# Performance work log

Hardware: AMD Instinct MI355X
Metric: run time of the kernel (lower is better)

The kernel has to match this reference:

```python
import math
import numpy as np
import jax, jax.numpy as jnp
from jax import lax

D_MODEL = 1024
BATCH = 16
SEQ = 256
DEPTH = 2
DEC_BATCH = 2
DEC_SEQ = 1024
PAST_LEN = 512

GRID_W = 64
Q_BLOCK = 128
EPS = 1e-6
ROPE_BASE = 10000.0

MLA_HEADS = 8
MLA_Q_RANK = 256
MLA_KV_RANK = 128
MLA_NOPE = 64
MLA_ROPE = 32
MLA_V = 64
MLA_QK = MLA_NOPE + MLA_ROPE
RET_HEADS = 4
RET_DK = 64
RET_DV = 128
RET_CHUNK = 64
DIFF_HEADS = 4
DIFF_DH = 64
DIFF_W = DIFF_HEADS * 2 * DIFF_DH
RWKV_HEADS = 8
RWKV_HS = 64
RWKV_W = RWKV_HEADS * RWKV_HS
RWKV_W_LORA = 64
RWKV_A_LORA = 64
RWKV_G_LORA = 128
D_FF = 2816

EVEN_SIZES = (MLA_Q_RANK, MLA_KV_RANK, MLA_ROPE, RET_HEADS * RET_DK, RET_HEADS * RET_DK, RET_HEADS * RET_DV, RET_HEADS * RET_DV)
EVEN_IN = sum(EVEN_SIZES)
RWKV_SIZES = (RWKV_W, RWKV_W, RWKV_W, RWKV_W_LORA, RWKV_W_LORA, RWKV_A_LORA, RWKV_A_LORA, RWKV_G_LORA)
RWKV_IN = sum(RWKV_SIZES)
ODD_SIZES = (DIFF_W, DIFF_W, DIFF_W, RWKV_IN)
ODD_IN = sum(ODD_SIZES)


def rms_norm(x, g):
    xf = x.astype(jnp.float32)
    y = xf * lax.rsqrt(jnp.mean(jnp.square(xf), axis=-1, keepdims=True) + EPS)
    return (y * g.astype(jnp.float32)).astype(x.dtype)


def split_cols(x, sizes):
    idx = np.cumsum(sizes)[:-1].tolist()
    return jnp.split(x, idx, axis=-1)


def modulation(cond, ada_w, ada_b):
    m = (jax.nn.silu(cond) @ ada_w + ada_b)[:, None, :]
    return jnp.split(m, 6, axis=-1)


def axial_rope(row, col, rot_dim):
    n_freq = rot_dim // 4
    inv = ROPE_BASE ** (-jnp.arange(n_freq, dtype=jnp.float32) / n_freq)
    ang = jnp.concatenate([row.astype(jnp.float32)[:, None] * inv, col.astype(jnp.float32)[:, None] * inv], -1)
    return jnp.cos(ang), jnp.sin(ang)


def apply_rope(x, cos, sin):
    shape = (x.shape[1],) + (1,) * (x.ndim - 3) + (cos.shape[-1],)
    cos, sin = cos.reshape(shape), sin.reshape(shape)
    xf = x.astype(jnp.float32)
    x1, x2 = xf[..., 0::2], xf[..., 1::2]
    out = jnp.stack([x1 * cos - x2 * sin, x1 * sin + x2 * cos], -1).reshape(x.shape)
    return out.astype(x.dtype)


def rope_tail(x, cos, sin):
    r = 2 * cos.shape[-1]
    return jnp.concatenate([x[..., :-r], apply_rope(x[..., -r:], cos, sin)], -1)


def centred_neighbours(x):
    xp = jnp.pad(x, ((0, 0), (1, 1), (0, 0)))
    return 0.5 * (xp[:, :-2] + xp[:, 2:])


def dwconv3(x, w, b):
    xp = jnp.pad(x, ((0, 0), (1, 1), (0, 0)))
    return xp[:, :-2] * w[0] + x * w[1] + xp[:, 2:] * w[2] + b


def attend_blocks(q, k, v):
    b, nq, h, dq = q.shape
    nb = nq // Q_BLOCK
    scale = dq ** -0.5
    qb = jnp.moveaxis(q.reshape(b, nb, Q_BLOCK, h, dq), 1, 0)

    def one_block(qi):
        s = jnp.einsum('bqhd,bkhd->bhqk', qi, k).astype(jnp.float32) * scale
        p = jax.nn.softmax(s, axis=-1).astype(v.dtype)
        return jnp.einsum('bhqk,bkhe->bqhe', p, v)

    o = lax.map(one_block, qb)
    return jnp.moveaxis(o, 0, 1).reshape(b, nq, h, v.shape[-1])


def diff_attend_blocks(q, k, v, lam):
    b, nq, h, _, d = q.shape
    nb = nq // Q_BLOCK
    scale = d ** -0.5
    qb = jnp.moveaxis(q.reshape(b, nb, Q_BLOCK, h, 2, d), 1, 0)

    def one_block(qi):
        s = jnp.einsum('bqhcd,bkhcd->bchqk', qi, k).astype(jnp.float32) * scale
        p = jax.nn.softmax(s, axis=-1)
        w = (p[:, 0] - lam * p[:, 1]).astype(v.dtype)
        return jnp.einsum('bhqk,bkhe->bqhe', w, v)

    o = lax.map(one_block, qb)
    return jnp.moveaxis(o, 0, 1).reshape(b, nq, h, v.shape[-1])


def retention_chunks(q, k, v, log_g, s0):
    b, n, h, _ = q.shape
    dv = v.shape[-1]
    nc = n // RET_CHUNK

    def chunks(t):
        return jnp.moveaxis(t.astype(jnp.float32).reshape(b, nc, RET_CHUNK, h, t.shape[-1]), 1, 0)

    pos = jnp.arange(RET_CHUNK, dtype=jnp.float32)
    diff = pos[:, None] - pos[None, :]
    intra = jnp.where(diff >= 0, jnp.exp(log_g[:, None, None] * jnp.maximum(diff, 0.0)), 0.0)
    q_dec = jnp.exp(log_g[None, :] * (pos[:, None] + 1.0))
    k_dec = jnp.exp(log_g[None, :] * (RET_CHUNK - 1.0 - pos[:, None]))
    c_dec = jnp.exp(log_g * RET_CHUNK)

    def step(state, inp):
        qc, kc, vc = inp
        scores = jnp.einsum('bihd,bjhd->bhij', qc, kc) * intra
        o = jnp.einsum('bhij,bjhe->bihe', scores, vc) + jnp.einsum('bihd,bhde->bihe', qc * q_dec[:, :, None], state)
        state = state * c_dec[:, None, None] + jnp.einsum('bjhd,bjhe->bhde', kc * k_dec[:, :, None], vc)
        return state, o

    state, o = lax.scan(step, s0.astype(jnp.float32), (chunks(q), chunks(k), chunks(v)))
    return jnp.moveaxis(o, 0, 1).reshape(b, n, h, dv), state


def retention_bidir(q, k, v, decay_logit, s0f, s0b):
    log_g = -jax.nn.softplus(-decay_logit.astype(jnp.float32))
    o_f, s_f = retention_chunks(q, k, v, log_g[0], s0f)
    o_b, s_b = retention_chunks(q[:, ::-1], k[:, ::-1], v[:, ::-1], log_g[1], s0b)
    return o_f + o_b[:, ::-1], s_f, s_b


def rwkv7_scan(r, decay, k, v, kk, a, s0):
    def step(state, inp):
        r_t, w_t, k_t, v_t, kk_t, a_t = inp
        sa = jnp.einsum('bhvk,bhk->bhv', state, kk_t)
        state = (state * w_t[:, :, None, :] - sa[..., None] * (kk_t * a_t)[:, :, None, :]
                 + v_t[..., None] * k_t[:, :, None, :])
        return state, jnp.einsum('bhvk,bhk->bhv', state, r_t)

    xs = tuple(jnp.moveaxis(t, 1, 0) for t in (r, decay, k, v, kk, a))
    state, y = lax.scan(step, s0.astype(jnp.float32), xs)
    return jnp.moveaxis(y, 0, 1), state


def rwkv_inputs(p, mu, w0, w_up, a0, a_up, g_up, k_k, k_a):
    b, n, _ = p.shape
    p = p + (centred_neighbours(p) - p) * mu
    r, k, v, wdf, wdb, adf, adb, gd = split_cols(p, RWKV_SIZES)
    hs = (b, n, RWKV_HEADS, RWKV_HS)
    r, k, v = (t.astype(jnp.float32).reshape(hs) for t in (r, k, v))
    kk = k * k_k.reshape(RWKV_HEADS, RWKV_HS)
    kk = kk * lax.rsqrt(jnp.sum(kk * kk, axis=-1, keepdims=True) + EPS)
    g = jax.nn.sigmoid(gd) @ g_up
    dirs = []
    for d, (wd, ad) in enumerate(((wdf, adf), (wdb, adb))):
        pre = (w0[d] + jnp.tanh(wd) @ w_up[d]).astype(jnp.float32)
        decay = jnp.exp(-jnp.exp(-jax.nn.softplus(-pre) - 0.5)).reshape(hs)
        a = jax.nn.sigmoid((a0[d] + ad @ a_up[d]).astype(jnp.float32)).reshape(hs)
        k_d = k * (1.0 + (a - 1.0) * k_a.reshape(RWKV_HEADS, RWKV_HS))
        dirs.append((decay, a, k_d))
    return r, v, kk, g, dirs


def rwkv_mix(rw, s0f, s0b, r_k, gn):
    r, v, kk, g, dirs = rw
    (w_f, a_f, k_f), (w_b, a_b, k_b) = dirs
    b, n = r.shape[:2]
    y_f, s_f = rwkv7_scan(r, w_f, k_f, v, kk, a_f, s0f)
    y_b, s_b = rwkv7_scan(r[:, ::-1], w_b[:, ::-1], k_b[:, ::-1], v[:, ::-1], kk[:, ::-1], a_b[:, ::-1], s0b)
    y = rms_norm(y_f + y_b[:, ::-1], gn.reshape(RWKV_HEADS, RWKV_HS))
    bonus = (jnp.sum(r * k_f * r_k, -1, keepdims=True) + jnp.sum(r * k_b * r_k, -1, keepdims=True)) * v
    return (y + bonus).reshape(b, n, RWKV_W) * g, s_f, s_b


def mla_keys_values(ckv, krope, w_ukv, kn):
    b, n, _ = ckv.shape
    kv = (ckv @ w_ukv).reshape(b, n, MLA_HEADS, MLA_NOPE + MLA_V)
    k_nope, v = kv[..., :MLA_NOPE], kv[..., MLA_NOPE:]
    k_rope = jnp.broadcast_to(krope[:, :, None, :], (b, n, MLA_HEADS, MLA_ROPE))
    return rms_norm(jnp.concatenate([k_nope, k_rope], -1), kn), v


def even_inputs(h, pe):
    w_in, q_norm, kv_norm, w_uq, w_ukv, qn, kn = pe[:7]
    b, n, _ = h.shape
    cq, ckv, krope, rq, rk, rv, rg = split_cols(h @ w_in, EVEN_SIZES)
    q = rms_norm((rms_norm(cq, q_norm) @ w_uq).reshape(b, n, MLA_HEADS, MLA_QK), qn)
    ckv = rms_norm(ckv, kv_norm)
    k, v = mla_keys_values(ckv, krope, w_ukv, kn)
    rq = rq.reshape(b, n, RET_HEADS, RET_DK)
    rk = rk.reshape(b, n, RET_HEADS, RET_DK) * (RET_DK ** -0.5)
    rv = rv.reshape(b, n, RET_HEADS, RET_DV)
    return q, k, v, ckv, krope, rq, rk, rv, rg


def even_output(mla_o, ret_o, rg, ret_gn, dtype):
    b, n = mla_o.shape[:2]
    ret = jax.nn.silu(rg) * rms_norm(ret_o, ret_gn.reshape(RET_HEADS, RET_DV)).reshape(b, n, -1)
    return jnp.concatenate([mla_o.reshape(b, n, -1).astype(dtype), ret.astype(dtype)], -1)


def even_context(h, pe):
    q, k, v, ckv, krope, rq, rk, rv, rg = even_inputs(h, pe)
    mla_o = attend_blocks(q, k, v)
    s0 = jnp.zeros((h.shape[0], RET_HEADS, RET_DK, RET_DV), jnp.float32)
    ret_o, s_f, s_b = retention_bidir(rq, rk, rv, pe[7], s0, s0)
    out = even_output(mla_o, ret_o, rg, pe[8], h.dtype)
    return out, ckv, krope, jnp.stack([s_f, s_b], 1).astype(h.dtype)


def even_latent(h, ckv_c, krope_c, st, pe, cos, sin):
    q, k, v, _, _, rq, rk, rv, rg = even_inputs(h, pe)
    q, k = rope_tail(q, cos, sin), rope_tail(k, cos, sin)
    k_c, v_c = mla_keys_values(ckv_c, krope_c, pe[4], pe[6])
    mla_o = attend_blocks(q, jnp.concatenate([k, k_c], 1), jnp.concatenate([v, v_c], 1))
    ret_o, _, _ = retention_bidir(rq, rk, rv, pe[7], st[:, 0], st[:, 1])
    return even_output(mla_o, ret_o, rg, pe[8], h.dtype)


def odd_inputs(h, po):
    w_in, qn, kn = po[:3]
    b, n, _ = h.shape
    dq, dk, dv, p = split_cols(h @ w_in, ODD_SIZES)
    q = rms_norm(dq.reshape(b, n, DIFF_HEADS, 2, DIFF_DH), qn)
    k = rms_norm(dk.reshape(b, n, DIFF_HEADS, 2, DIFF_DH), kn)
    v = dv.reshape(b, n, DIFF_HEADS, 2 * DIFF_DH)
    rw = rwkv_inputs(p, *po[5:13])
# ... rest of the reference not shown
```

## Files before the change

kernel.hip:

```cpp
#include <hip/hip_runtime.h>
#include <cstdio>
#include <cstdint>

#define LAS __attribute__((address_space(3)))
typedef unsigned short bf16_t;
typedef short bf16x8 __attribute__((ext_vector_type(8)));
typedef short bf16x4 __attribute__((ext_vector_type(4)));
typedef float f32x4 __attribute__((ext_vector_type(4)));
typedef float f32x2 __attribute__((ext_vector_type(2)));
typedef unsigned u32x2 __attribute__((ext_vector_type(2)));
typedef unsigned u32x4 __attribute__((ext_vector_type(4)));

#define REP_MASK 0u
#define ATT_REP 0
#define SCAN_REP 0
#ifndef CHUNKED_SCAN
#define CHUNKED_SCAN 1
#endif
#ifndef ONE_LAUNCH
#define ONE_LAUNCH 1
#endif

constexpr int NTHREADS = 512;
constexpr int LDS_BYTES = 144 * 1024;
// ... 98 lines not shown
    const float a = RDLANE(v, 0) + RDLANE(v, 16), b = RDLANE(v, 32) + RDLANE(v, 48);
    return lane < 32 ? a : b;
}
__device__ __forceinline__ float sigmoidf_(float x) { return 1.0f / (1.0f + __expf(-x)); }
__device__ __forceinline__ float siluf_(float x) { return x * sigmoidf_(x); }
__device__ __forceinline__ float tanhf_(float x) { return 1.0f - 2.0f / (__expf(2.0f * x) + 1.0f); }
__device__ __forceinline__ int cond_of(int row) { return row < NCTX ? 0 : 1 + ((row - NCTX) >> 10); }

#define XB_TMO      128
#define XB_XCNT(j)  (256  + 64 * (j))
#define XB_XSUB(j)  (1280 + 64 * (j))
#define XB_XGEN(j)  (2304 + 64 * (j))
#define XB_TOP      3328
#define XB_TOPGEN   3392
#define XCD_BAR_WORDS 3456
#define XB_SPIN_CAP (1u << 20)
__device__ __forceinline__ unsigned xb_ld(unsigned* p) { return __hip_atomic_load(p, __ATOMIC_RELAXED, __HIP_MEMORY_SCOPE_AGENT); }
__device__ __forceinline__ unsigned xb_add(unsigned* p, unsigned v) { return __hip_atomic_fetch_add(p, v, __ATOMIC_RELAXED, __HIP_MEMORY_SCOPE_AGENT); }
__device__ __forceinline__ unsigned xb_xcc_id() { return (unsigned)__builtin_amdgcn_s_getreg((3 << 11) | 20) & 0xFu; }
#define XB_SPIN(cond, bar) do { unsigned _sp = 0; while (cond) { __builtin_amdgcn_s_sleep(1); \
    if ((++_sp & 255u) == 0u) { if (xb_ld(&(bar)[XB_TMO])) break; if (_sp > XB_SPIN_CAP) { atomicAdd(&(bar)[XB_TMO], 1u); break; } } } } while (0)
struct XcdBarrier { unsigned* bar; unsigned x; volatile LAS unsigned* st; };
__device__ __forceinline__ XcdBarrier xcd_barrier_post(unsigned* bar, volatile LAS unsigned* st) {
    XcdBarrier b; b.bar = bar; b.x = xb_xcc_id(); b.st = st;
    if (threadIdx.x == 0) (void)xb_add(&bar[XB_XCNT(b.x)], 1u);
    return b;
}
__device__ __forceinline__ void xcd_barrier_complete(unsigned* bar, unsigned x, unsigned& nloc, unsigned& nx) {
    const unsigned G = gridDim.x * gridDim.y * gridDim.z;
    unsigned sum, cnt, mine, sp = 0u;
// ... 129 lines not shown
                    for (int n = 0; n < 2; ++n) acc[m][n] = __builtin_amdgcn_mfma_f32_16x16x32_bf16(Bf[n][k], Af[m][k], acc[m][n], 0, 0, 0);
            asm volatile("s_waitcnt lgkmcnt(0)" ::: "memory");
            __builtin_amdgcn_s_barrier(); asm volatile("" ::: "memory");
            b = b == 2 ? 0 : b + 1; bn = bn == 2 ? 0 : bn + 1;
        }
#pragma unroll
        for (int m = 0; m < 4; ++m)
#pragma unroll
            for (int n = 0; n < 2; ++n) E(pm * 128 + wr * 64 + m * 16 + fr, pn * 128 + wc * 32 + n * 16 + 4 * fq, acc[m][n]);
    }
#undef GS_STAGE
}

constexpr int HTB = 128 * 64 * 2;
struct BigDesc { const bf16_t* A; const bf16_t* Bt; int lda, ldb, nM, nN, nKS, Ksp; };
struct BUnit { int pm, pn, ks; };
__device__ __forceinline__ bool big_next(const BigDesc& g, int i, int G, int c, BUnit& u) {
    const int nNp = g.nN * g.nKS, nwg = g.nM * nNp;
    const long L = (long)i * G + c; if (L >= nwg) return false;
    int wgid = (int)L; { const int q = nwg / 8, r = nwg % 8, xcd = wgid % 8, off = wgid / 8; wgid = (xcd < r ? xcd * (q + 1) : r * (q + 1) + (xcd - r) * q) + off; }
    const int nig = 8 * nNp, gid = wgid / nig, fm = gid * 8, gsz = (g.nM - fm) < 8 ? (g.nM - fm) : 8;
    u.pm = fm + ((wgid % nig) % gsz); const int pnp = (wgid % nig) / gsz; u.pn = pnp / g.nKS; u.ks = pnp % g.nKS; return true;
}
__device__ __forceinline__ int perm32(int rho) { const int n = rho >> 4, i = rho & 15; return 8 * (i >> 2) + 4 * n + (i & 3); }
template <bool PERM, class Epi>
__device__ __forceinline__ void gemm_big(const Frame& F, const BigDesc g, const Epi& E) {
    LAS unsigned char* lds = F.lds;
    const int tid = F.tid, wid = F.wave, lane = F.lane, wr = wid >> 2, wc = wid & 3, fr = lane & 15, fq = lane >> 4;
    const int nt = g.Ksp / 64;
    unsigned voffA[2], voffB[2];
#pragma unroll
    for (int i = 0; i < 2; ++i) { int R, C; stage_rc(tid * 16 + i * 8192, R, C); const int Rb = PERM ? ((R & ~31) + perm32(R & 31)) : R; voffA[i] = (unsigned)(R * g.lda + C) * 2u; voffB[i] = (unsigned)(Rb * g.ldb + C) * 2u; }
    const size_t kstep = (size_t)(64 * 2);
    const size_t hstepA = (size_t)128 * g.lda * 2, hstepB = (size_t)128 * g.ldb * 2;
    const unsigned ldsw = (unsigned)wid * 1024u;
    const int aoff = lds_byte(wr * 64 + fr, fq * 8), boff = lds_byte(wc * 32 + fr, fq * 8);
#define PG8_SA(b, h) (((b) * 2 + (h)) * HTB)
#define PG8_SB(b, h) ((4 + (b) * 2 + (h)) * HTB)
#define PG8_STAGE(bufoff, gbase, voff) do { _Pragma("unroll") for (int _i = 0; _i < 2; ++_i) \
        __builtin_amdgcn_global_load_lds((const unsigned*)((const char*)(gbase) + (voff)[_i]), (LAS unsigned*)(lds + (bufoff) + ldsw + _i * 8192), 16, 0, 0); } while (0)
#define PG8_LDA(dst, b, h) do { _Pragma("unroll") for (int m = 0; m < 4; ++m) _Pragma("unroll") for (int k = 0; k < 2; ++k) dst[m][k] = *(const LAS bf16x8*)(lds + PG8_SA(b, h) + aoff + m * 2048 + k * 1024); } while (0)
#define PG8_LDB(dst, b, h) do { _Pragma("unroll") for (int n = 0; n < 2; ++n) _Pragma("unroll") for (int k = 0; k < 2; ++k) dst[n][k] = *(const LAS bf16x8*)(lds + PG8_SB(b, h) + boff + n * 2048 + k * 1024); } while (0)
#define PG8_MMA(ai, bj, At, Bt) do { __builtin_amdgcn_s_setprio(1); _Pragma("unroll") for (int m = 0; m < 4; ++m) _Pragma("unroll") for (int n = 0; n < 2; ++n) _Pragma("unroll") for (int k = 0; k < 2; ++k) \
        acc[ai][bj][m][n] = __builtin_amdgcn_mfma_f32_16x16x32_bf16(Bt[n][k], At[m][k], acc[ai][bj][m][n], 0, 0, 0); __builtin_amdgcn_s_setprio(0); } while (0)
#define PG8_WAIT_V(n) asm volatile("s_waitcnt vmcnt(" #n ")" ::: "memory")
#define PG8_WAIT_L(n) asm volatile("s_waitcnt lgkmcnt(" #n ")" ::: "memory")
#define PG8_BAR __builtin_amdgcn_s_barrier()
#define PG8_SCHED __builtin_amdgcn_sched_barrier(0)
#define PG8_UA(u) ((const char*)g.A + (size_t)(u).pm * 2 * hstepA + (size_t)(u).ks * g.Ksp * 2)
#define PG8_UB(u) ((const char*)g.Bt + (size_t)(u).pn * 2 * hstepB + (size_t)(u).ks * g.Ksp * 2)
    BUnit cur, nxt; int ui = 0;
    if (!big_next(g, 0, F.G, F.bid, cur)) return;
    f32x4 acc[2][2][4][2];
#pragma unroll
    for (int a = 0; a < 2; ++a)
#pragma unroll
        for (int b = 0; b < 2; ++b)
#pragma unroll
            for (int m = 0; m < 4; ++m)
#pragma unroll
                for (int n = 0; n < 2; ++n) acc[a][b][m][n] = (f32x4){0.f, 0.f, 0.f, 0.f};
    bf16x8 At[4][2], B0[2][2], B1[2][2];
    const char* cA = PG8_UA(cur); const char* cB = PG8_UB(cur);
    PG8_STAGE(PG8_SB(0, 0), cB, voffB); PG8_STAGE(PG8_SB(0, 1), cB + hstepB, voffB); PG8_STAGE(PG8_SA(0, 0), cA, voffA); PG8_STAGE(PG8_SA(0, 1), cA + hstepA, voffA);
    if (wr == 1) PG8_BAR;
    PG8_WAIT_V(2); PG8_BAR;
    PG8_STAGE(PG8_SB(1, 0), cB + kstep, voffB); PG8_STAGE(PG8_SA(1, 0), cA + kstep, voffA); PG8_STAGE(PG8_SB(1, 1), cB + hstepB + kstep, voffB);
    PG8_WAIT_V(6); PG8_BAR;
    for (;;) {
        const bool has_next = big_next(g, ui + 1, F.G, F.bid, nxt);
        const char* nA = has_next ? PG8_UA(nxt) : cA; const char* nB = has_next ? PG8_UB(nxt) : cB;
        for (int t = 0; t < nt; t += 2) {
            const bool last = (t == nt - 2);
            const char* a1 = cA + (size_t)(t + 1) * kstep;
            const char* a2 = last ? nA : cA + (size_t)(t + 2) * kstep; const char* b2 = last ? nB : cB + (size_t)(t + 2) * kstep;
            const char* a3 = a2 + kstep; const char* b3 = b2 + kstep;
            PG8_LDB(B0, 0, 0); PG8_LDB(B1, 0, 1); PG8_SCHED; PG8_LDA(At, 0, 0); PG8_STAGE(PG8_SA(1, 1), a1 + hstepA, voffA);
            PG8_WAIT_V(8); PG8_WAIT_L(0); PG8_BAR; PG8_MMA(0, 0, At, B0); PG8_MMA(0, 1, At, B1); PG8_BAR; PG8_SCHED;
            PG8_LDA(At, 0, 1); PG8_STAGE(PG8_SB(0, 0), b2, voffB); PG8_STAGE(PG8_SB(0, 1), b2 + hstepB, voffB); PG8_STAGE(PG8_SA(0, 0), a2, voffA);
            PG8_WAIT_V(8); PG8_WAIT_L(0); PG8_BAR; PG8_MMA(1, 0, At, B0); PG8_MMA(1, 1, At, B1); PG8_BAR; PG8_SCHED;
            PG8_LDB(B0, 1, 0); PG8_LDB(B1, 1, 1); PG8_SCHED; PG8_LDA(At, 1, 0); PG8_STAGE(PG8_SA(0, 1), a2 + hstepA, voffA);
            PG8_WAIT_V(8); PG8_WAIT_L(0); PG8_BAR; PG8_MMA(0, 0, At, B0); PG8_MMA(0, 1, At, B1); PG8_BAR; PG8_SCHED;
            PG8_LDA(At, 1, 1); PG8_STAGE(PG8_SB(1, 0), b3, voffB); PG8_STAGE(PG8_SB(1, 1), b3 + hstepB, voffB); PG8_STAGE(PG8_SA(1, 0), a3, voffA);
            PG8_WAIT_V(8); PG8_WAIT_L(0); PG8_BAR; PG8_MMA(1, 0, At, B0); PG8_MMA(1, 1, At, B1); PG8_BAR; PG8_SCHED;
        }
        if (wr == 0) PG8_BAR;
        {
            const int row0 = cur.pm * 256 + wr * 64 + fr, col0 = cur.pn * 256 + wc * 32 + (PERM ? 8 : 4) * fq;
#pragma unroll
            for (int ai = 0; ai < 2; ++ai)
#pragma unroll
                for (int m = 0; m < 4; ++m)
#pragma unroll
                    for (int bj = 0; bj < 2; ++bj) {
                        if constexpr (PERM) E.e8(row0 + ai * 128 + m * 16, col0 + bj * 128, acc[ai][bj][m][0], acc[ai][bj][m][1], cur.ks);
                        else {
#pragma unroll
                            for (int n = 0; n < 2; ++n) E(row0 + ai * 128 + m * 16, col0 + bj * 128 + n * 16, acc[ai][bj][m][n], cur.ks);
                        }
                    }
        }
        if (!has_next) break;
#pragma unroll
        for (int a = 0; a < 2; ++a)
#pragma unroll
            for (int b = 0; b < 2; ++b)
#pragma unroll
                for (int m = 0; m < 4; ++m)
#pragma unroll
                    for (int n = 0; n < 2; ++n) acc[a][b][m][n] = (f32x4){0.f, 0.f, 0.f, 0.f};
        cur = nxt; cA = nA; cB = nB; ++ui;
        if (wr == 1) PG8_BAR;
    }
    PG8_WAIT_V(0);
    PG8_BAR;
#undef PG8_SA
#undef PG8_SB
#undef PG8_STAGE
#undef PG8_LDA
#undef PG8_LDB
#undef PG8_MMA
#undef PG8_WAIT_V
#undef PG8_WAIT_L
#undef PG8_BAR
#undef PG8_SCHED
#undef PG8_UA
#undef PG8_UB
}

__device__ __forceinline__ void upgate_tile(int pm, int& rowbase, int& vlo, int& vhi, bool& first, bool& last) {
    if (pm < 16) { rowbase = pm * 256; vlo = 0; vhi = 255; first = true; last = true; return; }
    const int s = (pm - 16) / 5, i = (pm - 16) % 5;
    const int start = i == 0 ? 0 : (i == 1 ? 254 : (i == 2 ? 508 : (i == 3 ? 762 : 768)));
    rowbase = NCTX + s * 1024 + start; first = i == 0; last = i == 4;
    vlo = i == 0 ? 0 : (i == 4 ? 249 : 1); vhi = i == 4 ? 255 : 254;
}
__device__ __forceinline__ void gemm_upgate(const Frame& F, const bf16_t* A, const bf16_t* Bt, const float* cw, const float* cb, bf16_t* ACT) {
    LAS unsigned char* lds = F.lds;
    const int tid = F.tid, wid = F.wave, lane = F.lane, wr = wid >> 2, wc = wid & 3, fr = lane & 15, fq = lane >> 4;
    constexpr int K = 1024, nt = K / 64, UP = 528;
    BigDesc g{A, Bt, K, K, 26, 22, 1, K};
    unsigned voffA[2], voffB[2];
#pragma unroll
    for (int i = 0; i < 2; ++i) { int R, C; stage_rc(tid * 16 + i * 8192, R, C); voffA[i] = (unsigned)(R * K + C) * 2u; voffB[i] = voffA[i]; }
    const size_t kstep = (size_t)(64 * 2), hstep = (size_t)128 * K * 2;
    const unsigned ldsw = (unsigned)wid * 1024u;
    const int aoff = lds_byte(wr * 64 + fr, fq * 8), boff = lds_byte(wc * 32 + fr, fq * 8);
#define PG8_SA(b, h) (((b) * 2 + (h)) * HTB)
#define PG8_SB(b, h) ((4 + (b) * 2 + (h)) * HTB)
#define PG8_STAGE(bufoff, gbase, voff) do { _Pragma("unroll") for (int _i = 0; _i < 2; ++_i) \
        __builtin_amdgcn_global_load_lds((const unsigned*)((const char*)(gbase) + (voff)[_i]), (LAS unsigned*)(lds + (bufoff) + ldsw + _i * 8192), 16, 0, 0); } while (0)
#define PG8_LDA(dst, b, h) do { _Pragma("unroll") for (int m = 0; m < 4; ++m) _Pragma("unroll") for (int k = 0; k < 2; ++k) dst[m][k] = *(const LAS bf16x8*)(lds + PG8_SA(b, h) + aoff + m * 2048 + k * 1024); } while (0)
#define PG8_LDB(dst, b, h) do { _Pragma("unroll") for (int n = 0; n < 2; ++n) _Pragma("unroll") for (int k = 0; k < 2; ++k) dst[n][k] = *(const LAS bf16x8*)(lds + PG8_SB(b, h) + boff + n * 2048 + k * 1024); } while (0)
#define PG8_MMA(ai, bj, At, Bt_) do { __builtin_amdgcn_s_setprio(1); _Pragma("unroll") for (int m = 0; m < 4; ++m) _Pragma("unroll") for (int n = 0; n < 2; ++n) _Pragma("unroll") for (int k = 0; k < 2; ++k) \
        acc[ai][bj][m][n] = __builtin_amdgcn_mfma_f32_16x16x32_bf16(Bt_[n][k], At[m][k], acc[ai][bj][m][n], 0, 0, 0); __builtin_amdgcn_s_setprio(0); } while (0)
#define PG8_WAIT_V(n) asm volatile("s_waitcnt vmcnt(" #n ")" ::: "memory")
#define PG8_WAIT_L(n) asm volatile("s_waitcnt lgkmcnt(" #n ")" ::: "memory")
#define PG8_BAR __builtin_amdgcn_s_barrier()
#define PG8_SCHED __builtin_amdgcn_sched_barrier(0)
    for (int ui = 0;; ++ui) {
        BUnit cur;
        int hm = -1;
        if (F.G == 256 && ui == 2) { if (F.bid >= 120 || !big_next(g, 2, F.G, F.bid >> 1, cur)) break; hm = F.bid & 1; }
        else if (!big_next(g, ui, F.G, F.bid, cur)) break;
        unsigned voffBh[2];
#pragma unroll
        for (int i = 0; i < 2; ++i) { int R, C; stage_rc(tid * 16 + i * 8192, R, C); const int Rs = hm < 0 ? R : R + 64 * hm + (R >= 64 ? 64 : 0); voffBh[i] = (unsigned)(Rs * K + C) * 2u; }
        int rowbase; { int a_, b_; bool c_, d_; upgate_tile(cur.pm, rowbase, a_, b_, c_, d_); }
        f32x4 acc[2][2][4][2];
#pragma unroll
        for (int a = 0; a < 2; ++a)
#pragma unroll
            for (int b = 0; b < 2; ++b)
#pragma unroll
                for (int m = 0; m < 4; ++m)
#pragma unroll
                    for (int n = 0; n < 2; ++n) acc[a][b][m][n] = (f32x4){0.f, 0.f, 0.f, 0.f};
        bf16x8 At[4][2], B0[2][2], B1[2][2];
        const char* cA = (const char*)A + (size_t)rowbase * K * 2; const char* cB = (const char*)Bt + (size_t)cur.pn * 2 * hstep;
// ... 167 lines not shown
            red[(kg * 3 + 0) * 64 + col] = a0; red[(kg * 3 + 1) * 64 + col] = a1; red[(kg * 3 + 2) * 64 + col] = a2;
            __syncthreads();
            if (F.tid < 192) {
                const int c = F.tid >> 6, cc = F.tid & 63; float s = 0.f;
#pragma unroll
                for (int q = 0; q < 8; ++q) s += red[(q * 3 + c) * 64 + cc];
                mod[(size_t)(l * 3 + c) * 6144 + n0 + cc] = s + p.in(11)[l * 6144 + n0 + cc];
            }
            __syncthreads();
        }
    }
    cvt_group(F, p, 0, 0, F.G, 192);
}

__device__ __forceinline__ void phase_norm(const Frame& F, const float* xa, const float* xb, const bf16_t* part, const float* gate, float* xout,
                                           const float* g, const float* sc, const float* sh, bf16_t* hb, bool do_norm) {
    const int nw = F.G * 8;
    for (int row = F.bid * 8 + F.wave; row < NTOK; row += nw) {
        const float* x = row < NCTX ? xa + (size_t)row * 1024 : xb + (size_t)(row - NCTX) * 1024;
        const int c = cond_of(row);
        f32x4 v[4]; float ss = 0.f;
#pragma unroll
        for (int i = 0; i < 4; ++i) {
            const int col = i * 256 + F.lane * 4;
            v[i] = *(const f32x4*)(x + col);
            if (part) {
                const u32x2 q0 = *(const u32x2*)(part + (size_t)row * 1024 + col), q1 = *(const u32x2*)(part + (size_t)NTOK * 1024 + (size_t)row * 1024 + col);
                const f32x4 ps = (f32x4){bf2f(q0.x & 0xffffu) + bf2f(q1.x & 0xffffu), bf2f(q0.x >> 16) + bf2f(q1.x >> 16), bf2f(q0.y & 0xffffu) + bf2f(q1.y & 0xffffu), bf2f(q0.y >> 16) + bf2f(q1.y >> 16)};
                const f32x4 gt = *(const f32x4*)(gate + c * 6144 + col);
                v[i] = v[i] + gt * ps;
                *(f32x4*)(xout + (size_t)row * 1024 + col) = v[i];
            }
            ss += v[i][0] * v[i][0] + v[i][1] * v[i][1] + v[i][2] * v[i][2] + v[i][3] * v[i][3];
        }
        if (!do_norm) continue;
        ss = wave_sum(ss);
        const float rstd = rsqrtf(ss * (1.0f / 1024.0f) + EPS);
#pragma unroll
        for (int i = 0; i < 4; ++i) {
            const int col = i * 256 + F.lane * 4;
            const f32x4 gg = *(const f32x4*)(g + col), s1 = *(const f32x4*)(sc + c * 6144 + col), s0 = *(const f32x4*)(sh + c * 6144 + col);
            f32x4 h;
#pragma unroll
// ... 1049 lines not shown
constexpr size_t WS_PARTA = WS_BIG;
constexpr size_t WS_PARTD = WS_U;
static_assert(WS_PARTD + (size_t)2 * NTOK * 1024 * 4 <= WS_ACT, "down-projection slabs overlap ACT");
template <int l>
__device__ __forceinline__ void layer_phases(const Frame& F, const PRef& p, const int lo, const int hi, const XcdBarrier bar) {
    constexpr int pb = 1 + l * 12;
    if (IN(pb + 0)) { REPS(pb + 0) {
        unsigned char* ws = p.ws(); const float* ml = (const float*)(ws + WS_MOD) + (size_t)l * 3 * 6144;
        if (l == 0) phase_norm(F, p.in(0), p.in(1), nullptr, nullptr, nullptr, p.in(12), ml + 1024, ml + 0, (bf16_t*)(ws + WS_HB), true);
        else { float* xbuf = p.out(); phase_norm(F, xbuf, xbuf + (size_t)NCTX * 1024, (const bf16_t*)(ws + WS_PARTD), (const float*)(ws + WS_MOD) + 5120, xbuf, p.in(12) + 1024, ml + 1024, ml + 0, (bf16_t*)(ws + WS_HB), true); }
        } END(pb + 0); }
    if (IN(pb + 1)) { REPS(pb + 1) {
        unsigned char* ws = p.ws();
        if (l == 0) { BigDesc g{(const bf16_t*)(ws + WS_HB), (const bf16_t*)(ws + WS_WAIN), 1024, 1024, 24, 8, 1, 1024}; EpiF32WT E{wt_rsrc(ws + WS_P0, (size_t)NTOK * 2048 * 4), 2048}; gemm_big<false>(F, g, E); if (F.G == 256) cvt_group(F, p, 1, 192, 64, 0); else cvt_group(F, p, 1, 0, F.G, 0); }
        else {
            { BigDesc g{(const bf16_t*)(ws + WS_HB), (const bf16_t*)(ws + WS_WBIN), 1024, 1024, 24, F.G == 256 ? 10 : 14, 1, 1024}; EpiF32WT E{wt_rsrc(ws + WS_P1, (size_t)NTOK * 3584 * 4), 3584}; gemm_big<false>(F, g, E); }
            if (F.G == 256) {
                GemmDesc g{(const bf16_t*)(ws + WS_HB), (const bf16_t*)(ws + WS_WBIN) + (size_t)2560 * 1024, 1024, 1024, NTOK, 896, 1024}; EpiF32 E{(float*)(ws + WS_P1) + 2560, 3584, 896};
                if (F.bid >= 240) gemm_s(F, g, E, 0, F.bid - 240, 16, 48);
                else { gemm_s(F, g, E, 0, 48 + F.bid, 1, 49 + F.bid); if (F.bid < 48) gemm_s(F, g, E, 0, 288 + F.bid, 1, 289 + F.bid); }
            }
        }
        } END(pb + 1);
    }
    if (IN(pb + 2)) { REPS(pb + 2) { if (l == 0) phase_l0_tok(F, p); else phase_l1_tok(F, p); } END(pb + 2); }
    if (IN(pb + 3)) { REPS(pb + 3) {
        unsigned char* ws = p.ws();
        if (l == 0) {
            { GemmDesc g{(const bf16_t*)(ws + WS_CQN), (const bf16_t*)(ws + WS_WUQ), 256, 256, NTOK, 768, 256}; EpiF32 E{(float*)(ws + WS_QRAW), 768, 768}; gemm_s(F, g, E, 0); }
            { GemmDesc g{(const bf16_t*)(ws + WS_CKVN), (const bf16_t*)(ws + WS_WUKV), 128, 128, NKROW, 1024, 128}; EpiF32 E{(float*)(ws + WS_KVRAW), 1024, 1024}; gemm_s(F, g, E, 48 * 6); }
            phase_l0_prefix(F, p, 48 * 6 + 56 * 8);
        } else {
            const bf16_t* TW = (const bf16_t*)(ws + WS_TW); const bf16_t* AD = (const bf16_t*)(ws + WS_AD); const bf16_t* SG = (const bf16_t*)(ws + WS_SG);
            float* DEC = (float*)(ws + WS_DEC); float* AA = (float*)(ws + WS_AA);
            { GemmDesc g{TW, (const bf16_t*)(ws + WS_WWUP), 128, 64, NTOK, 512, 64}; EpiDecay E{DEC, p.in(34)}; gemm_s(F, g, E, 0); }
            { GemmDesc g{TW + 64, (const bf16_t*)(ws + WS_WWUP) + 512 * 64, 128, 64, NTOK, 512, 64}; EpiDecay E{DEC + (size_t)NTOK * 512, p.in(34) + 512}; gemm_s(F, g, E, 192); }
// ... 15 lines not shown
    if (l == 1 && IN(pb + 6)) { REPS(pb + 6) { phase_l1_comb(F, p); } END(pb + 6); }
    if (IN(pb + 7)) { REPS(pb + 7) {
        unsigned char* ws = p.ws();
        BigDesc g{(const bf16_t*)(ws + WS_OB), (const bf16_t*)(ws + WS_WOUT) + (size_t)l * 1024 * 1024, 1024, 1024, 24, 4, 2, 512};
        EpiPartWT E{wt_rsrc(ws + WS_PARTA, (size_t)2 * NTOK * 1024 * 2), (size_t)NTOK * 1024}; gemm_big<true>(F, g, E);
        if (l == 0) { if (F.G == 256) cvt_group(F, p, 3, 192, 64, 0); else cvt_group(F, p, 3, 0, F.G, 0); }
        } END(pb + 7);
    }
    if (IN(pb + 8)) { REPS(pb + 8) {
        unsigned char* ws = p.ws(); const float* ml = (const float*)(ws + WS_MOD) + (size_t)l * 3 * 6144; float* xbuf = p.out();
        const float* xa = l == 0 ? p.in(0) : xbuf; const float* xb = l == 0 ? p.in(1) : xbuf + (size_t)NCTX * 1024;
        phase_norm(F, xa, xb, (const bf16_t*)(ws + WS_PARTA), ml + 2048, xbuf, p.in(13) + l * 1024, ml + 4096, ml + 3072, (bf16_t*)(ws + WS_HB), true); } END(pb + 8); }
    if (IN(pb + 9)) { REPS(pb + 9) {
        unsigned char* ws = p.ws();
        const bf16_t* wup = (const bf16_t*)(ws + WS_WUP) + (size_t)l * 5632 * 1024;
        gemm_upgate(F, (const bf16_t*)(ws + WS_HB), wup, p.in(16) + (size_t)l * 3 * 5632, p.in(17) + (size_t)l * 5632, (bf16_t*)(ws + WS_ACT));
        } END(pb + 9);
    }
    if (IN(pb + 11)) { REPS(pb + 11) {
        unsigned char* ws = p.ws();
        BigDesc g{(const bf16_t*)(ws + WS_ACT), (const bf16_t*)(ws + WS_WDN) + (size_t)l * 1024 * 2816, 2816, 2816, 24, 4, 2, 1408};
        EpiPartWT E{wt_rsrc(ws + WS_PARTD, (size_t)2 * NTOK * 1024 * 2), (size_t)NTOK * 1024}; gemm_big<true>(F, g, E);
        if (l == 0) { if (F.G == 256) cvt_group(F, p, 2, 192, 64, 0); else cvt_group(F, p, 2, 0, F.G, 0); }
        } END(pb + 11);
    }
}

__global__ void __launch_bounds__(NTHREADS, 2) fwd_kernel(Params kp) {
    extern __shared__ __attribute__((aligned(16))) unsigned char lds_raw[];
    Frame F;
    F.lds = (LAS unsigned char*)lds_raw + LDS_WORK;
    F.tid = threadIdx.x; F.lane = F.tid & 63; F.wave = __builtin_amdgcn_readfirstlane(F.tid >> 6); F.G = gridDim.x; F.bid = blockIdx.x;
    {
        LAS unsigned* pw = (LAS unsigned*)((LAS unsigned char*)lds_raw + 64);
        if (F.tid < (int)(sizeof(Params) / 4)) pw[F.tid] = ((const unsigned*)&kp)[F.tid];
        if (F.tid < 4) ((LAS unsigned*)((LAS unsigned char*)lds_raw))[F.tid] = 0u;
    }
    __syncthreads();
    PRef p; p.w = (const LAS unsigned*)((LAS unsigned char*)lds_raw + 64);
    const int lo = kp.ph_lo, hi = kp.ph_hi;
    XcdBarrier bar; bar.bar = nullptr; bar.x = 0; bar.st = nullptr;
#if ONE_LAUNCH
    bar = xcd_barrier_post((unsigned*)(p.ws() + WS_BAR), (volatile LAS unsigned*)((LAS unsigned char*)lds_raw));
#endif
#ifdef EXTRA_BARS
    for (int i_ = 0; i_ < EXTRA_BARS; ++i_) SEAM();
#endif
    if (IN(0)) { REPS(0) { phase_prep(F, p); } END(0); }
    layer_phases<0>(F, p, lo, hi, bar);
    layer_phases<1>(F, p, lo, hi, bar);
    if (IN(25)) {
        unsigned char* ws = p.ws(); float* xbuf = p.out();
        phase_norm(F, xbuf, xbuf + (size_t)NCTX * 1024, (const bf16_t*)(ws + WS_PARTD), (const float*)(ws + WS_MOD) + 3 * 6144 + 5120, xbuf, nullptr, nullptr, nullptr, nullptr, false);
    }
}

extern "C" void kernel_launch(void* const* d_in, const int* in_sizes, int n_in, void* d_out, int out_size, void* d_ws, size_t ws_size, hipStream_t stream) {
    static int grid = 0;
    if (grid == 0) {
        if (n_in != 43 || (size_t)out_size != OUT_END || ws_size < WS_END) { fprintf(stderr, "kernel_launch: unexpected shapes: n_in %d out %d ws %zu (need %zu)\n", n_in, out_size, ws_size, (size_t)WS_END); grid = -1; return; }
        int dev = 0, cus = 0, per_cu = 0;
        if (hipGetDevice(&dev) != hipSuccess || hipDeviceGetAttribute(&cus, hipDeviceAttributeMultiprocessorCount, dev) != hipSuccess) { grid = -1; return; }
        if (hipFuncSetAttribute((const void*)fwd_kernel, hipFuncAttributeMaxDynamicSharedMemorySize, LDS_BYTES) != hipSuccess) { fprintf(stderr, "kernel_launch: hipFuncSetAttribute failed\n"); grid = -1; return; }
        if (hipOccupancyMaxActiveBlocksPerMultiprocessor(&per_cu, (const void*)fwd_kernel, NTHREADS, LDS_BYTES) != hipSuccess || per_cu < 1) { fprintf(stderr, "kernel_launch: occupancy query says %d blocks per CU\n", per_cu); grid = -1; (void)hipGetLastError(); return; }
        grid = cus;
    }
    if (grid < 0) return;
    Params p{};
// ... 16 lines not shown
```

Before: 911.7 us.

## Rebalance GEMM tail waves: half-tile tail units and merged up/down FFN scheduling

Adds a half-N-tile tail mode to the big GEMM so the last partial wave is split across twice as many workgroups. It uses this for the layer-1 input projection in place of the old separate small-GEMM tail. For the last layer's FFN, the up/gate tail is moved into the down-projection phase on 120 workgroups, with an atomic counter handoff. The down GEMM then uses a custom unit map with uneven 4-way K splits for some tiles, and the final norm sums four partial buffers for those rows. The aim is to cut idle workgroups in tail waves and a phase barrier. The cost is extra partial-buffer traffic, a spin-wait dependency, and more complex index logic.

```diff
diff --git a/kernel.hip b/kernel.hip
--- a/kernel.hip
+++ b/kernel.hip
@@ -136,6 +136,7 @@
 #define XB_TOP      3328
 #define XB_TOPGEN   3392
 #define XCD_BAR_WORDS 3456
+#define UPDONE_WORD 3520
 #define XB_SPIN_CAP (1u << 20)
 __device__ __forceinline__ unsigned xb_ld(unsigned* p) { return __hip_atomic_load(p, __ATOMIC_RELAXED, __HIP_MEMORY_SCOPE_AGENT); }
 __device__ __forceinline__ unsigned xb_add(unsigned* p, unsigned v) { return __hip_atomic_fetch_add(p, v, __ATOMIC_RELAXED, __HIP_MEMORY_SCOPE_AGENT); }
@@ -295,20 +296,38 @@
 
 constexpr int HTB = 128 * 64 * 2;
 struct BigDesc { const bf16_t* A; const bf16_t* Bt; int lda, ldb, nM, nN, nKS, Ksp; };
-struct BUnit { int pm, pn, ks; };
+struct BUnit { int pm, pn, ks, hm; };
 __device__ __forceinline__ bool big_next(const BigDesc& g, int i, int G, int c, BUnit& u) {
     const int nNp = g.nN * g.nKS, nwg = g.nM * nNp;
     const long L = (long)i * G + c; if (L >= nwg) return false;
     int wgid = (int)L; { const int q = nwg / 8, r = nwg % 8, xcd = wgid % 8, off = wgid / 8; wgid = (xcd < r ? xcd * (q + 1) : r * (q + 1) + (xcd - r) * q) + off; }
     const int nig = 8 * nNp, gid = wgid / nig, fm = gid * 8, gsz = (g.nM - fm) < 8 ? (g.nM - fm) : 8;
-    u.pm = fm + ((wgid % nig) % gsz); const int pnp = (wgid % nig) / gsz; u.pn = pnp / g.nKS; u.ks = pnp % g.nKS; return true;
-}
+    u.pm = fm + ((wgid % nig) % gsz); const int pnp = (wgid % nig) / gsz; u.pn = pnp / g.nKS; u.ks = pnp % g.nKS; u.hm = -1; return true;
+}
+template <bool HALFTAIL>
+__device__ __forceinline__ bool big_next_h(const BigDesc& g, int i, int G, int c, BUnit& u) {
+    if constexpr (!HALFTAIL) return big_next(g, i, G, c, u);
+    else {
+        const int nwg = g.nM * g.nN * g.nKS, nfr = nwg / G, rem = nwg - nfr * G;
+        if (i < nfr || 2 * rem > G) return big_next(g, i, G, c, u);
+        if (i > nfr || c >= 2 * rem) return false;
+        big_next(g, nfr, G, c >> 1, u); u.hm = c & 1; return true;
+    }
+}
+__device__ __forceinline__ bool down_merged_unit(int i, int bid, BUnit& u) {
+    if (i > 0 || (bid >= 112 && bid < 120)) return false;
+    u.hm = -1;
+    if (bid >= 120) { const int a = bid - 120, tl = a >> 1; u.ks = a & 1; u.pm = tl >> 2; u.pn = tl & 3; }
+    else { const int tl = 68 + (bid >> 2); u.ks = bid & 3; u.pm = tl >> 2; u.pn = tl & 3; }
+    return true;
+}
+__device__ __forceinline__ int down_merged_k0(int bid, int ks) { return bid >= 120 ? ks * 1408 : (ks == 0 ? 0 : (ks == 1 ? 12 : (ks == 2 ? 22 : 34))) * 64; }
+__device__ __forceinline__ int down_merged_nt(int bid, int ks) { return bid >= 120 ? 22 : ((ks & 1) ? 10 : 12); }
 __device__ __forceinline__ int perm32(int rho) { const int n = rho >> 4, i = rho & 15; return 8 * (i >> 2) + 4 * n + (i & 3); }
-template <bool PERM, class Epi>
+template <bool PERM, class Epi, bool HALFTAIL = false, int UMODE = 0>
 __device__ __forceinline__ void gemm_big(const Frame& F, const BigDesc g, const Epi& E) {
     LAS unsigned char* lds = F.lds;
     const int tid = F.tid, wid = F.wave, lane = F.lane, wr = wid >> 2, wc = wid & 3, fr = lane & 15, fq = lane >> 4;
-    const int nt = g.Ksp / 64;
     unsigned voffA[2], voffB[2];
 #pragma unroll
     for (int i = 0; i < 2; ++i) { int R, C; stage_rc(tid * 16 + i * 8192, R, C); const int Rb = PERM ? ((R & ~31) + perm32(R & 31)) : R; voffA[i] = (unsigned)(R * g.lda + C) * 2u; voffB[i] = (unsigned)(Rb * g.ldb + C) * 2u; }
@@ -328,10 +347,13 @@
 #define PG8_WAIT_L(n) asm volatile("s_waitcnt lgkmcnt(" #n ")" ::: "memory")
 #define PG8_BAR __builtin_amdgcn_s_barrier()
 #define PG8_SCHED __builtin_amdgcn_sched_barrier(0)
-#define PG8_UA(u) ((const char*)g.A + (size_t)(u).pm * 2 * hstepA + (size_t)(u).ks * g.Ksp * 2)
-#define PG8_UB(u) ((const char*)g.Bt + (size_t)(u).pn * 2 * hstepB + (size_t)(u).ks * g.Ksp * 2)
+#define PG8_K0(u) (UMODE == 1 ? down_merged_k0(F.bid, (u).ks) : (u).ks * g.Ksp)
+#define PG8_UA(u) ((const char*)g.A + (size_t)(u).pm * 2 * hstepA + (size_t)PG8_K0(u) * 2)
+#define PG8_UB(u) ((const char*)g.Bt + (size_t)((u).pn * 2 + (HALFTAIL && (u).hm > 0 ? 1 : 0)) * hstepB + (size_t)PG8_K0(u) * 2)
+#define PG8_NEXT(i, u) (UMODE == 1 ? down_merged_unit(i, F.bid, u) : big_next_h<HALFTAIL>(g, i, F.G, F.bid, u))
+#define PG8_UH(u) ((HALFTAIL && (u).hm >= 0) ? (size_t)0 : hstepB)
     BUnit cur, nxt; int ui = 0;
-    if (!big_next(g, 0, F.G, F.bid, cur)) return;
+    if (!PG8_NEXT(0, cur)) return;
     f32x4 acc[2][2][4][2];
 #pragma unroll
     for (int a = 0; a < 2; ++a)
@@ -342,38 +364,41 @@
 #pragma unroll
                 for (int n = 0; n < 2; ++n) acc[a][b][m][n] = (f32x4){0.f, 0.f, 0.f, 0.f};
     bf16x8 At[4][2], B0[2][2], B1[2][2];
-    const char* cA = PG8_UA(cur); const char* cB = PG8_UB(cur);
-    PG8_STAGE(PG8_SB(0, 0), cB, voffB); PG8_STAGE(PG8_SB(0, 1), cB + hstepB, voffB); PG8_STAGE(PG8_SA(0, 0), cA, voffA); PG8_STAGE(PG8_SA(0, 1), cA + hstepA, voffA);
+    const char* cA = PG8_UA(cur); const char* cB = PG8_UB(cur); size_t cH = PG8_UH(cur);
+    PG8_STAGE(PG8_SB(0, 0), cB, voffB); PG8_STAGE(PG8_SB(0, 1), cB + cH, voffB); PG8_STAGE(PG8_SA(0, 0), cA, voffA); PG8_STAGE(PG8_SA(0, 1), cA + hstepA, voffA);
     if (wr == 1) PG8_BAR;
     PG8_WAIT_V(2); PG8_BAR;
-    PG8_STAGE(PG8_SB(1, 0), cB + kstep, voffB); PG8_STAGE(PG8_SA(1, 0), cA + kstep, voffA); PG8_STAGE(PG8_SB(1, 1), cB + hstepB + kstep, voffB);
+    PG8_STAGE(PG8_SB(1, 0), cB + kstep, voffB); PG8_STAGE(PG8_SA(1, 0), cA + kstep, voffA); PG8_STAGE(PG8_SB(1, 1), cB + cH + kstep, voffB);
     PG8_WAIT_V(6); PG8_BAR;
     for (;;) {
-        const bool has_next = big_next(g, ui + 1, F.G, F.bid, nxt);
-        const char* nA = has_next ? PG8_UA(nxt) : cA; const char* nB = has_next ? PG8_UB(nxt) : cB;
+        const bool has_next = PG8_NEXT(ui + 1, nxt);
+        const int nt = UMODE == 1 ? down_merged_nt(F.bid, cur.ks) : g.Ksp / 64;
+        const char* nA = has_next ? PG8_UA(nxt) : cA; const char* nB = has_next ? PG8_UB(nxt) : cB; const size_t nH = has_next ? PG8_UH(nxt) : cH;
+        const bool full = !HALFTAIL || cur.hm < 0;
         for (int t = 0; t < nt; t += 2) {
             const bool last = (t == nt - 2);
             const char* a1 = cA + (size_t)(t + 1) * kstep;
             const char* a2 = last ? nA : cA + (size_t)(t + 2) * kstep; const char* b2 = last ? nB : cB + (size_t)(t + 2) * kstep;
-            const char* a3 = a2 + kstep; const char* b3 = b2 + kstep;
+            const char* a3 = a2 + kstep; const char* b3 = b2 + kstep; const size_t h2 = last ? nH : cH;
             PG8_LDB(B0, 0, 0); PG8_LDB(B1, 0, 1); PG8_SCHED; PG8_LDA(At, 0, 0); PG8_STAGE(PG8_SA(1, 1), a1 + hstepA, voffA);
-            PG8_WAIT_V(8); PG8_WAIT_L(0); PG8_BAR; PG8_MMA(0, 0, At, B0); PG8_MMA(0, 1, At, B1); PG8_BAR; PG8_SCHED;
-            PG8_LDA(At, 0, 1); PG8_STAGE(PG8_SB(0, 0), b2, voffB); PG8_STAGE(PG8_SB(0, 1), b2 + hstepB, voffB); PG8_STAGE(PG8_SA(0, 0), a2, voffA);
-            PG8_WAIT_V(8); PG8_WAIT_L(0); PG8_BAR; PG8_MMA(1, 0, At, B0); PG8_MMA(1, 1, At, B1); PG8_BAR; PG8_SCHED;
+            PG8_WAIT_V(8); PG8_WAIT_L(0); PG8_BAR; PG8_MMA(0, 0, At, B0); if (full) PG8_MMA(0, 1, At, B1); PG8_BAR; PG8_SCHED;
+            PG8_LDA(At, 0, 1); PG8_STAGE(PG8_SB(0, 0), b2, voffB); PG8_STAGE(PG8_SB(0, 1), b2 + h2, voffB); PG8_STAGE(PG8_SA(0, 0), a2, voffA);
+            PG8_WAIT_V(8); PG8_WAIT_L(0); PG8_BAR; PG8_MMA(1, 0, At, B0); if (full) PG8_MMA(1, 1, At, B1); PG8_BAR; PG8_SCHED;
             PG8_LDB(B0, 1, 0); PG8_LDB(B1, 1, 1); PG8_SCHED; PG8_LDA(At, 1, 0); PG8_STAGE(PG8_SA(0, 1), a2 + hstepA, voffA);
-            PG8_WAIT_V(8); PG8_WAIT_L(0); PG8_BAR; PG8_MMA(0, 0, At, B0); PG8_MMA(0, 1, At, B1); PG8_BAR; PG8_SCHED;
-            PG8_LDA(At, 1, 1); PG8_STAGE(PG8_SB(1, 0), b3, voffB); PG8_STAGE(PG8_SB(1, 1), b3 + hstepB, voffB); PG8_STAGE(PG8_SA(1, 0), a3, voffA);
-            PG8_WAIT_V(8); PG8_WAIT_L(0); PG8_BAR; PG8_MMA(1, 0, At, B0); PG8_MMA(1, 1, At, B1); PG8_BAR; PG8_SCHED;
+            PG8_WAIT_V(8); PG8_WAIT_L(0); PG8_BAR; PG8_MMA(0, 0, At, B0); if (full) PG8_MMA(0, 1, At, B1); PG8_BAR; PG8_SCHED;
+            PG8_LDA(At, 1, 1); PG8_STAGE(PG8_SB(1, 0), b3, voffB); PG8_STAGE(PG8_SB(1, 1), b3 + h2, voffB); PG8_STAGE(PG8_SA(1, 0), a3, voffA);
+            PG8_WAIT_V(8); PG8_WAIT_L(0); PG8_BAR; PG8_MMA(1, 0, At, B0); if (full) PG8_MMA(1, 1, At, B1); PG8_BAR; PG8_SCHED;
         }
         if (wr == 0) PG8_BAR;
         {
-            const int row0 = cur.pm * 256 + wr * 64 + fr, col0 = cur.pn * 256 + wc * 32 + (PERM ? 8 : 4) * fq;
+            const int row0 = cur.pm * 256 + wr * 64 + fr, col0 = cur.pn * 256 + (HALFTAIL && cur.hm > 0 ? 128 : 0) + wc * 32 + (PERM ? 8 : 4) * fq;
 #pragma unroll
             for (int ai = 0; ai < 2; ++ai)
 #pragma unroll
                 for (int m = 0; m < 4; ++m)
 #pragma unroll
                     for (int bj = 0; bj < 2; ++bj) {
+                        if (bj == 1 && !full) continue;
                         if constexpr (PERM) E.e8(row0 + ai * 128 + m * 16, col0 + bj * 128, acc[ai][bj][m][0], acc[ai][bj][m][1], cur.ks);
                         else {
 #pragma unroll
@@ -390,7 +415,7 @@
                 for (int m = 0; m < 4; ++m)
 #pragma unroll
                     for (int n = 0; n < 2; ++n) acc[a][b][m][n] = (f32x4){0.f, 0.f, 0.f, 0.f};
-        cur = nxt; cA = nA; cB = nB; ++ui;
+        cur = nxt; cA = nA; cB = nB; cH = nH; ++ui;
         if (wr == 1) PG8_BAR;
     }
     PG8_WAIT_V(0);
@@ -407,6 +432,9 @@
 #undef PG8_SCHED
 #undef PG8_UA
 #undef PG8_UB
+#undef PG8_UH
+#undef PG8_NEXT
+#undef PG8_K0
 }
 
 __device__ __forceinline__ void upgate_tile(int pm, int& rowbase, int& vlo, int& vhi, bool& first, bool& last) {
@@ -416,7 +444,7 @@
     rowbase = NCTX + s * 1024 + start; first = i == 0; last = i == 4;
     vlo = i == 0 ? 0 : (i == 4 ? 249 : 1); vhi = i == 4 ? 255 : 254;
 }
-__device__ __forceinline__ void gemm_upgate(const Frame& F, const bf16_t* A, const bf16_t* Bt, const float* cw, const float* cb, bf16_t* ACT) {
+__device__ __forceinline__ void gemm_upgate(const Frame& F, const bf16_t* A, const bf16_t* Bt, const float* cw, const float* cb, bf16_t* ACT, const int mode) {
     LAS unsigned char* lds = F.lds;
     const int tid = F.tid, wid = F.wave, lane = F.lane, wr = wid >> 2, wc = wid & 3, fr = lane & 15, fq = lane >> 4;
     constexpr int K = 1024, nt = K / 64, UP = 528;
@@ -442,8 +470,17 @@
     for (int ui = 0;; ++ui) {
         BUnit cur;
         int hm = -1;
-        if (F.G == 256 && ui == 2) { if (F.bid >= 120 || !big_next(g, 2, F.G, F.bid >> 1, cur)) break; hm = F.bid & 1; }
-        else if (!big_next(g, ui, F.G, F.bid, cur)) break;
+        if (mode == 0) {
+            if (F.G == 256 && ui == 2) { if (F.bid >= 120 || !big_next(g, 2, F.G, F.bid >> 1, cur)) break; hm = F.bid & 1; }
+            else if (!big_next(g, ui, F.G, F.bid, cur)) break;
+        } else if (mode == 1) {
+            if (ui >= 2) break;
+            BigDesc g23 = g; g23.nM = 23;
+            if (!big_next(g23, ui, 256, F.bid, cur)) { cur.pm = 23; cur.pn = ui * 256 + F.bid - 506; }
+        } else {
+            if (ui >= 1 || F.bid >= 120) break;
+            const int j = (F.bid >> 1) + 6; cur.pm = 23 + j / 22; cur.pn = j % 22; hm = F.bid & 1;
+        }
         unsigned voffBh[2];
 #pragma unroll
         for (int i = 0; i < 2; ++i) { int R, C; stage_rc(tid * 16 + i * 8192, R, C); const int Rs = hm < 0 ? R : R + 64 * hm + (R >= 64 ? 64 : 0); voffBh[i] = (unsigned)(Rs * K + C) * 2u; }
@@ -641,7 +678,7 @@
 }
 
 __device__ __forceinline__ void phase_norm(const Frame& F, const float* xa, const float* xb, const bf16_t* part, const float* gate, float* xout,
-                                           const float* g, const float* sc, const float* sh, bf16_t* hb, bool do_norm) {
+                                           const float* g, const float* sc, const float* sh, bf16_t* hb, bool do_norm, const int q4row = NTOK) {
     const int nw = F.G * 8;
     for (int row = F.bid * 8 + F.wave; row < NTOK; row += nw) {
         const float* x = row < NCTX ? xa + (size_t)row * 1024 : xb + (size_t)(row - NCTX) * 1024;
@@ -653,7 +690,11 @@
             v[i] = *(const f32x4*)(x + col);
             if (part) {
                 const u32x2 q0 = *(const u32x2*)(part + (size_t)row * 1024 + col), q1 = *(const u32x2*)(part + (size_t)NTOK * 1024 + (size_t)row * 1024 + col);
-                const f32x4 ps = (f32x4){bf2f(q0.x & 0xffffu) + bf2f(q1.x & 0xffffu), bf2f(q0.x >> 16) + bf2f(q1.x >> 16), bf2f(q0.y & 0xffffu) + bf2f(q1.y & 0xffffu), bf2f(q0.y >> 16) + bf2f(q1.y >> 16)};
+                f32x4 ps = (f32x4){bf2f(q0.x & 0xffffu) + bf2f(q1.x & 0xffffu), bf2f(q0.x >> 16) + bf2f(q1.x >> 16), bf2f(q0.y & 0xffffu) + bf2f(q1.y & 0xffffu), bf2f(q0.y >> 16) + bf2f(q1.y >> 16)};
+                if (row >= q4row) {
+                    const u32x2 q2 = *(const u32x2*)(part + (size_t)2 * NTOK * 1024 + (size_t)row * 1024 + col), q3 = *(const u32x2*)(part + (size_t)3 * NTOK * 1024 + (size_t)row * 1024 + col);
+                    ps = ps + (f32x4){bf2f(q2.x & 0xffffu) + bf2f(q3.x & 0xffffu), bf2f(q2.x >> 16) + bf2f(q3.x >> 16), bf2f(q2.y & 0xffffu) + bf2f(q3.y & 0xffffu), bf2f(q2.y >> 16) + bf2f(q3.y >> 16)};
+                }
                 const f32x4 gt = *(const f32x4*)(gate + c * 6144 + col);
                 v[i] = v[i] + gt * ps;
                 *(f32x4*)(xout + (size_t)row * 1024 + col) = v[i];
@@ -1733,12 +1774,7 @@
         unsigned char* ws = p.ws();
         if (l == 0) { BigDesc g{(const bf16_t*)(ws + WS_HB), (const bf16_t*)(ws + WS_WAIN), 1024, 1024, 24, 8, 1, 1024}; EpiF32WT E{wt_rsrc(ws + WS_P0, (size_t)NTOK * 2048 * 4), 2048}; gemm_big<false>(F, g, E); if (F.G == 256) cvt_group(F, p, 1, 192, 64, 0); else cvt_group(F, p, 1, 0, F.G, 0); }
         else {
-            { BigDesc g{(const bf16_t*)(ws + WS_HB), (const bf16_t*)(ws + WS_WBIN), 1024, 1024, 24, F.G == 256 ? 10 : 14, 1, 1024}; EpiF32WT E{wt_rsrc(ws + WS_P1, (size_t)NTOK * 3584 * 4), 3584}; gemm_big<false>(F, g, E); }
-            if (F.G == 256) {
-                GemmDesc g{(const bf16_t*)(ws + WS_HB), (const bf16_t*)(ws + WS_WBIN) + (size_t)2560 * 1024, 1024, 1024, NTOK, 896, 1024}; EpiF32 E{(float*)(ws + WS_P1) + 2560, 3584, 896};
-                if (F.bid >= 240) gemm_s(F, g, E, 0, F.bid - 240, 16, 48);
-                else { gemm_s(F, g, E, 0, 48 + F.bid, 1, 49 + F.bid); if (F.bid < 48) gemm_s(F, g, E, 0, 288 + F.bid, 1, 289 + F.bid); }
-            }
+            BigDesc g{(const bf16_t*)(ws + WS_HB), (const bf16_t*)(ws + WS_WBIN), 1024, 1024, 24, 14, 1, 1024}; EpiF32WT E{wt_rsrc(ws + WS_P1, (size_t)NTOK * 3584 * 4), 3584}; gemm_big<false, EpiF32WT, true>(F, g, E);
         }
         } END(pb + 1);
     }
@@ -1784,14 +1820,31 @@
     if (IN(pb + 9)) { REPS(pb + 9) {
         unsigned char* ws = p.ws();
         const bf16_t* wup = (const bf16_t*)(ws + WS_WUP) + (size_t)l * 5632 * 1024;
-        gemm_upgate(F, (const bf16_t*)(ws + WS_HB), wup, p.in(16) + (size_t)l * 3 * 5632, p.in(17) + (size_t)l * 5632, (bf16_t*)(ws + WS_ACT));
+        gemm_upgate(F, (const bf16_t*)(ws + WS_HB), wup, p.in(16) + (size_t)l * 3 * 5632, p.in(17) + (size_t)l * 5632, (bf16_t*)(ws + WS_ACT), (l == 1 && F.G == 256) ? 1 : 0);
         } END(pb + 9);
     }
     if (IN(pb + 11)) { REPS(pb + 11) {
         unsigned char* ws = p.ws();
         BigDesc g{(const bf16_t*)(ws + WS_ACT), (const bf16_t*)(ws + WS_WDN) + (size_t)l * 1024 * 2816, 2816, 2816, 24, 4, 2, 1408};
-        EpiPartWT E{wt_rsrc(ws + WS_PARTD, (size_t)2 * NTOK * 1024 * 2), (size_t)NTOK * 1024}; gemm_big<true>(F, g, E);
-        if (l == 0) { if (F.G == 256) cvt_group(F, p, 2, 192, 64, 0); else cvt_group(F, p, 2, 0, F.G, 0); }
+        if (l == 1 && F.G == 256) {
+            unsigned* updone = (unsigned*)(ws + WS_BAR) + UPDONE_WORD;
+            if (F.bid < 120) {
+                const bf16_t* wup = (const bf16_t*)(ws + WS_WUP) + (size_t)l * 5632 * 1024;
+                gemm_upgate(F, (const bf16_t*)(ws + WS_HB), wup, p.in(16) + (size_t)l * 3 * 5632, p.in(17) + (size_t)l * 5632, (bf16_t*)(ws + WS_ACT), 2);
+                asm volatile("s_waitcnt vmcnt(0)" ::: "memory");
+                __syncthreads();
+                if (F.tid == 0) {
+                    __builtin_amdgcn_fence(__ATOMIC_RELEASE, "agent");
+                    (void)xb_add(updone, 1u);
+                    if (F.bid >= 64 && F.bid < 112) { XB_SPIN(xb_ld(updone) < 120u, (unsigned*)(ws + WS_BAR)); __builtin_amdgcn_fence(__ATOMIC_ACQUIRE, "agent"); }
+                }
+                __syncthreads();
+            }
+            EpiPartWT E{wt_rsrc(ws + WS_PARTD, (size_t)4 * NTOK * 1024 * 2), (size_t)NTOK * 1024}; gemm_big<true, EpiPartWT, false, 1>(F, g, E);
+        } else {
+            EpiPartWT E{wt_rsrc(ws + WS_PARTD, (size_t)2 * NTOK * 1024 * 2), (size_t)NTOK * 1024}; gemm_big<true>(F, g, E);
+            if (l == 0) { if (F.G == 256) cvt_group(F, p, 2, 192, 64, 0); else cvt_group(F, p, 2, 0, F.G, 0); }
+        }
         } END(pb + 11);
     }
 }
@@ -1821,7 +1874,7 @@
     layer_phases<1>(F, p, lo, hi, bar);
     if (IN(25)) {
         unsigned char* ws = p.ws(); float* xbuf = p.out();
-        phase_norm(F, xbuf, xbuf + (size_t)NCTX * 1024, (const bf16_t*)(ws + WS_PARTD), (const float*)(ws + WS_MOD) + 3 * 6144 + 5120, xbuf, nullptr, nullptr, nullptr, nullptr, false);
+        phase_norm(F, xbuf, xbuf + (size_t)NCTX * 1024, (const bf16_t*)(ws + WS_PARTD), (const float*)(ws + WS_MOD) + 3 * 6144 + 5120, xbuf, nullptr, nullptr, nullptr, nullptr, false, F.G == 256 ? 17 * 256 : NTOK);
     }
 }
 
```

Result: no change. 901.9 us (-1.1%).
